# Kernel optimization log

Hardware: AMD Instinct MI355X
Metric: run time of the kernel (lower is better)

The kernel has to match this reference:

```python
"""Hybrid decoder layer: parallel head groups (GLA linear attention + MoBA block-sparse attention)
sharing one combined input projection and one output projection, followed by a PEER
product-key expert-retrieval channel mixer. Both sub-layers are pre-RMSNorm residual.

Inputs:  x (BATCH, SEQ, D_MODEL) float32 plus per-layer parameters stacked on a leading DEPTH axis.
Output:  (BATCH, SEQ, D_MODEL)
"""
import jax, jax.numpy as jnp
from jax import lax

D_MODEL = 1024
BATCH = 4
SEQ = 4096
DEPTH = 1

GLA_HEADS = 4
GLA_DK = 64
GLA_DV = 128
GLA_RANK = 16
GLA_TAU = 16.0
GLA_CHUNK = 64
MOBA_HEADS = 8
MOBA_HD = 64
MOBA_BLOCK = 256
MOBA_TOPK = 3
MOBA_QCHUNK = 64
ROPE_THETA = 10000.0
MIX_WIDTH = GLA_HEADS * GLA_DV + MOBA_HEADS * MOBA_HD
IN_SPLITS = (GLA_HEADS * GLA_DK, GLA_HEADS * GLA_DK, GLA_HEADS * GLA_DV, GLA_HEADS * GLA_DV,
             GLA_RANK, MOBA_HEADS * MOBA_HD, MOBA_HEADS * MOBA_HD, MOBA_HEADS * MOBA_HD)
IN_WIDTH = sum(IN_SPLITS)
PEER_HEADS = 8
PEER_NKEYS = 128
PEER_N = PEER_NKEYS * PEER_NKEYS
PEER_QDIM = 256
PEER_TOPK = 16
PEER_TOKCHUNK = 128
EPS = 1e-6


def rmsnorm(x, w):
    xf = x.astype(jnp.float32)
    y = xf * lax.rsqrt(jnp.mean(xf * xf, axis=-1, keepdims=True) + EPS)
    return (y * w.astype(jnp.float32)).astype(x.dtype)


def rope(x, pos):
    hd = x.shape[-1]
    half = hd // 2
    inv = ROPE_THETA ** (-jnp.arange(half, dtype=jnp.float32) / half)
    ang = pos.astype(jnp.float32)[:, None] * inv[None, :]
    cos, sin = jnp.cos(ang), jnp.sin(ang)
    xf = x.astype(jnp.float32)
    x1, x2 = xf[..., :half], xf[..., half:]
    return jnp.concatenate([x1 * cos - x2 * sin, x2 * cos + x1 * sin], axis=-1).astype(x.dtype)


def to_heads(t, h):
    b, s, _ = t.shape
    return t.reshape(b, s, h, -1).transpose(0, 2, 1, 3)


def from_heads(t):
    b, h, s, d = t.shape
    return t.transpose(0, 2, 1, 3).reshape(b, s, h * d)


def gla_chunked(q, k, v, log_a):
    """Gated linear attention: S_t = diag(a_t) S_{t-1} + k_t^T v_t, o_t = q_t S_t.
    q, k, log_a: (B,H,S,dk) float32; v: (B,H,S,dv) float32."""
    B, H, S, dk = q.shape
    dv = v.shape[-1]
    C = GLA_CHUNK
    nc = S // C
    q, k, g = (t.reshape(B, H, nc, C, dk) for t in (q, k, log_a))
    v = v.reshape(B, H, nc, C, dv)
    b = jnp.cumsum(g, axis=3)
    b_last = b[:, :, :, -1:, :]
    q_d = q * jnp.exp(b) * (dk ** -0.5)
    k_in = k * jnp.exp(-b)
    k_st = k * jnp.exp(b_last - b)
    causal = jnp.tril(jnp.ones((C, C), dtype=bool))
    A = jnp.where(causal, jnp.einsum('bhnid,bhnjd->bhnij', q_d, k_in), 0.0)
    o_intra = jnp.einsum('bhnij,bhnje->bhnie', A, v)
    upd = jnp.einsum('bhncd,bhnce->bhnde', k_st, v)
    decay = jnp.exp(b_last[:, :, :, 0, :])

    def step(state, inp):
        dec, u = inp
        return dec[..., None] * state + u, state

    init = jnp.zeros((B, H, dk, dv), jnp.float32)
    _, s_before = lax.scan(step, init, (jnp.moveaxis(decay, 2, 0), jnp.moveaxis(upd, 2, 0)))
    s_before = jnp.moveaxis(s_before, 0, 2)
    o_inter = jnp.einsum('bhncd,bhnde->bhnce', q_d, s_before)
    return (o_intra + o_inter).reshape(B, H, S, dv)


def moba_attention(q, k, v):
    """MoBA: each query attends causally to its own block plus the top-min(3, #past)
    fully-past blocks ranked by q . mean(k over block); selected blocks are gathered.
    q, k, v: (B,H,S,hd)."""
    B, H, S, hd = q.shape
    Sp = ((S + MOBA_BLOCK - 1) // MOBA_BLOCK) * MOBA_BLOCK
    padw = ((0, 0), (0, 0), (0, Sp - S), (0, 0))
    q, k, v = (jnp.pad(t, padw) for t in (q, k, v))
    nb = Sp // MOBA_BLOCK
    K = min(MOBA_TOPK, nb)
    kb = k.reshape(B, H, nb, MOBA_BLOCK, hd)
    vb = v.reshape(B, H, nb, MOBA_BLOCK, hd)
    kbar = jnp.mean(kb.astype(jnp.float32), axis=3)
    scale = hd ** -0.5
    bi = jnp.arange(B)[:, None, None, None]
    hi = jnp.arange(H)[None, :, None, None]
    nq = Sp // MOBA_QCHUNK

    def one_chunk(c):
        q0 = c * MOBA_QCHUNK
        qc = lax.dynamic_slice_in_dim(q, q0, MOBA_QCHUNK, axis=2)
        blk = q0 // MOBA_BLOCK
        bscore = jnp.einsum('bhqd,bhnd->bhqn', qc.astype(jnp.float32), kbar)
        bscore = jnp.where(jnp.arange(nb) < blk, bscore, -jnp.inf)
        _, idx = lax.top_k(bscore, K)
        valid = jnp.arange(K) < blk
        kg = kb[bi, hi, idx]
        vg = vb[bi, hi, idx]
        s_sel = jnp.einsum('bhqd,bhqkld->bhqkl', qc, kg).astype(jnp.float32) * scale
        s_sel = jnp.where(valid[:, None], s_sel, -jnp.inf)
        k_own = lax.dynamic_index_in_dim(kb, blk, axis=2, keepdims=False)
        v_own = lax.dynamic_index_in_dim(vb, blk, axis=2, keepdims=False)
        s_own = jnp.einsum('bhqd,bhld->bhql', qc, k_own).astype(jnp.float32) * scale
        qpos = q0 + jnp.arange(MOBA_QCHUNK)
        kpos = blk * MOBA_BLOCK + jnp.arange(MOBA_BLOCK)
        s_own = jnp.where(kpos[None, :] <= qpos[:, None], s_own, -jnp.inf)
        logits = jnp.concatenate([s_sel.reshape(B, H, MOBA_QCHUNK, K * MOBA_BLOCK), s_own], axis=-1)
        p = jax.nn.softmax(logits, axis=-1).astype(v.dtype)
        p_sel = p[..., :K * MOBA_BLOCK].reshape(B, H, MOBA_QCHUNK, K, MOBA_BLOCK)
        p_own = p[..., K * MOBA_BLOCK:]
        return (jnp.einsum('bhqkl,bhqkld->bhqd', p_sel, vg)
                + jnp.einsum('bhql,bhld->bhqd', p_own, v_own))

    out = lax.map(one_chunk, jnp.arange(nq))
    out = jnp.moveaxis(out, 0, 2).reshape(B, H, Sp, hd)
    return out[:, :, :S]


def peer_ffn(xn, w_query, subkeys, u_tab, v_tab):
    """PEER: 8 retrieval heads, product keys (2 x 128 sub-keys), top-16 per half ->
    256 candidates -> top-16, softmax gates; expert e adds g_e * v_e * gelu(u_e . x)."""
    B, S, D = xn.shape
    T = B * S
    xt = xn.reshape(T, D)
    q = (xt @ w_query).reshape(T, PEER_HEADS, 2, PEER_QDIM // 2)
    s = jnp.einsum('thpd,hpkd->thpk', q, subkeys).astype(jnp.float32)
    sv, si = lax.top_k(s, PEER_TOPK)
    cand = (sv[:, :, 0, :, None] + sv[:, :, 1, None, :]).reshape(T, PEER_HEADS, PEER_TOPK * PEER_TOPK)
    cand_id = (si[:, :, 0, :, None] * PEER_NKEYS + si[:, :, 1, None, :]).reshape(T, PEER_HEADS, PEER_TOPK * PEER_TOPK)
    top_s, pos = lax.top_k(cand, PEER_TOPK)
    expert = jnp.take_along_axis(cand_id, pos, axis=-1)
    gate = jax.nn.softmax(top_s, axis=-1)
    nchunk = T // PEER_TOKCHUNK

    def apply(args):
        xc, ec, gc = args
        ug = u_tab[ec]
        vg = v_tab[ec]
        act = jax.nn.gelu(jnp.einsum('thkd,td->thk', ug, xc).astype(jnp.float32), approximate=False)
        w = (gc * act).astype(vg.dtype)
        return jnp.einsum('thk,thkd->td', w, vg)

    out = lax.map(apply, (xt.reshape(nchunk, PEER_TOKCHUNK, D),
                          expert.reshape(nchunk, PEER_TOKCHUNK, PEER_HEADS, PEER_TOPK),
                          gate.reshape(nchunk, PEER_TOKCHUNK, PEER_HEADS, PEER_TOPK)))
    return out.reshape(B, S, D)


def setup_inputs(seed: int = 0) -> dict:
    key = jax.random.key(seed)
    ks = jax.random.split(key, 15)
    L, D = DEPTH, D_MODEL
    nrm = jax.random.normal
    return {
        "x": nrm(ks[0], (BATCH, SEQ, D), jnp.float32),
        "norm1_w": 1.0 + 0.02 * nrm(ks[1], (L, D), jnp.float32),
        "w_in": nrm(ks[2], (L, D, IN_WIDTH), jnp.float32) * D ** -0.5,
        "gla_w_alpha": nrm(ks[3], (L, GLA_RANK, GLA_HEADS * GLA_DK), jnp.float32) * GLA_RANK ** -0.5,
        "gla_b_alpha": 0.1 * nrm(ks[4], (L, GLA_HEADS * GLA_DK), jnp.float32),
        "gla_out_norm_w": 1.0 + 0.02 * nrm(ks[5], (L, GLA_DV), jnp.float32),
        "moba_q_norm_w": 1.0 + 0.02 * nrm(ks[6], (L, MOBA_HD), jnp.float32),
        "moba_k_norm_w": 1.0 + 0.02 * nrm(ks[7], (L, MOBA_HD), jnp.float32),
        "mix_scale": 1.0 + 0.02 * nrm(ks[8], (L, MIX_WIDTH), jnp.float32),
        "w_out": nrm(ks[9], (L, MIX_WIDTH, D), jnp.float32) * MIX_WIDTH ** -0.5,
        "norm2_w": 1.0 + 0.02 * nrm(ks[10], (L, D), jnp.float32),
        "peer_w_query": nrm(ks[11], (L, D, PEER_HEADS * PEER_QDIM), jnp.float32) * D ** -0.5,
        "peer_subkeys": nrm(ks[12], (L, PEER_HEADS, 2, PEER_NKEYS, PEER_QDIM // 2), jnp.float32) * (PEER_QDIM // 2) ** -0.5,
        "peer_u": nrm(ks[13], (L, PEER_N, D), jnp.float32) * D ** -0.5,
        "peer_v": nrm(ks[14], (L, PEER_N, D), jnp.float32) * (PEER_HEADS * PEER_TOPK) ** -0.5,
    }


def reference(x, norm1_w, w_in, gla_w_alpha, gla_b_alpha, gla_out_norm_w, moba_q_norm_w,
              moba_k_norm_w, mix_scale, w_out, norm2_w, peer_w_query, peer_subkeys, peer_u, peer_v):
    B, S, _ = x.shape
    pos = jnp.arange(S)
    offsets = []
    acc = 0
    for w in IN_SPLITS[:-1]:
        acc += w
        offsets.append(acc)
    for l in range(DEPTH):
        xn = rmsnorm(x, norm1_w[l])
        proj = xn @ w_in[l]
        gq, gk, gv, ggate, gr, mq, mk, mv = jnp.split(proj, offsets, axis=-1)
        log_a = jax.nn.log_sigmoid((gr @ gla_w_alpha[l] + gla_b_alpha[l]).astype(jnp.float32)) / GLA_TAU
        o_gla = gla_chunked(to_heads(gq, GLA_HEADS).astype(jnp.float32),
                            to_heads(gk, GLA_HEADS).astype(jnp.float32),
                            to_heads(gv, GLA_HEADS).astype(jnp.float32),
                            to_heads(log_a, GLA_HEADS))
        o_gla = from_heads(rmsnorm(o_gla, gla_out_norm_w[l])).astype(x.dtype)
        o_gla = o_gla * jax.nn.silu(ggate)
        qh = rope(rmsnorm(to_heads(mq, MOBA_HEADS), moba_q_norm_w[l]), pos)
        kh = rope(rmsnorm(to_heads(mk, MOBA_HEADS), moba_k_norm_w[l]), pos)
        o_moba = from_heads(moba_attention(qh, kh, to_heads(mv, MOBA_HEADS)))
        mixed = jnp.concatenate([o_gla, o_moba], axis=-1) * mix_scale[l]
        x = x + mixed @ w_out[l]
        x = x + peer_ffn(rmsnorm(x, norm2_w[l]), peer_w_query[l], peer_subkeys[l], peer_u[l], peer_v[l])
    return x
```

## Files before the change

kernel.hip:

```cpp
#include <hip/hip_runtime.h>
#include <hip/hip_cooperative_groups.h>
#include <cstdio>
namespace cg = cooperative_groups;

#define REP0 1
#ifndef SPLIT_GATHER
#define SPLIT_GATHER 2
#endif
#define REPG 1
#define REP4 1
#define REP3 1
#define REP8 1
#define REP9 1
#ifndef MEGA
#define MEGA 1
#endif

typedef unsigned short bf16_t;
typedef short bf16x8 __attribute__((ext_vector_type(8)));
typedef short bf16x4 __attribute__((ext_vector_type(4)));
typedef float f32x4 __attribute__((ext_vector_type(4)));
typedef unsigned u32x4 __attribute__((ext_vector_type(4)));
typedef unsigned u32x2 __attribute__((ext_vector_type(2)));
#define LAS __attribute__((address_space(3)))

constexpr int T_ = 16384, D_ = 1024, S_ = 4096;
constexpr int NPROJ = 3072;
constexpr int C_GQ = 0, C_GK = 256, C_GV = 512, C_GG = 1024, C_MQ = 1536, C_MK = 2048, C_MV = 2560;
constexpr int WIN_LD = 3088;
constexpr float EPS_ = 1e-6f;
constexpr int LDS_BYTES = 131072;
constexpr int NTHR = 512;

constexpr size_t MB = 1024 * 1024;
constexpr size_t WS_WIN = 0, WS_WOUT = 6 * MB, WS_WQ = 8 * MB, WS_U = 12 * MB, WS_V = 44 * MB, WS_XN = 76 * MB,
                 WS_PROJ = 108 * MB, WS_MIXED = 204 * MB, WS_GR = 236 * MB, WS_DECAY = 237 * MB,
                 WS_ROPE = 237 * MB + 256 * 1024, WS_SK = 238 * MB + 256 * 1024, WS_END = 239 * MB;
constexpr size_t OUT_GVT = 0, OUT_MVT = 16 * MB, OUT_KBAR = 32 * MB;

struct Params {
    const float *x, *norm1_w, *w_in, *w_alpha, *b_alpha, *gla_onw, *mqw, *mkw, *mix_scale, *w_out, *norm2_w, *w_query, *subkeys, *peer_u, *peer_v;
    float* out; unsigned char* ws; int ph_lo, ph_hi;
};

__device__ __forceinline__ bf16_t f2bf(float f) { unsigned u = __float_as_uint(f); u += 0x7FFFu + ((u >> 16) & 1u); return (bf16_t)(u >> 16); }
__device__ __forceinline__ float bf2f(bf16_t b) { return __uint_as_float(((unsigned)b) << 16); }
__device__ __forceinline__ unsigned pk2(float lo, float hi) { unsigned r; asm volatile("v_cvt_pk_bf16_f32 %0, %1, %2" : "=v"(r) : "v"(lo), "v"(hi)); return r; }
__device__ __forceinline__ float lo_f(unsigned w) { return __uint_as_float(w << 16); }
__device__ __forceinline__ float hi_f(unsigned w) { return __uint_as_float(w & 0xffff0000u); }
__device__ __forceinline__ void unpack8(const u32x4 w, float* f) { f[0] = lo_f(w.x); f[1] = hi_f(w.x); f[2] = lo_f(w.y); f[3] = hi_f(w.y); f[4] = lo_f(w.z); f[5] = hi_f(w.z); f[6] = lo_f(w.w); f[7] = hi_f(w.w); }
__device__ __forceinline__ float wave_sum(float v) { for (int o = 32; o > 0; o >>= 1) v += __shfl_xor(v, o); return v; }
__device__ __forceinline__ unsigned ordf(float f) { unsigned u = __float_as_uint(f); return (u & 0x80000000u) ? ~u : (u | 0x80000000u); }
__device__ __forceinline__ float unordf(unsigned o) { unsigned u = (o & 0x80000000u) ? (o & 0x7fffffffu) : ~o; return __uint_as_float(u); }
__device__ __forceinline__ bf16x8 as_bf16x8(u32x4 v) { union { u32x4 a; bf16x8 b; } t; t.a = v; return t.b; }
__device__ __forceinline__ bf16x8 as_bf16x8_2(u32x2 lo, u32x2 hi) { union { unsigned a[4]; bf16x8 b; } t; t.a[0] = lo.x; t.a[1] = lo.y; t.a[2] = hi.x; t.a[3] = hi.y; return t.b; }
__device__ __forceinline__ bf16x4 as_bf16x4(u32x2 v) { union { u32x2 a; bf16x4 b; } t; t.a = v; return t.b; }
__device__ __forceinline__ int otid() { int t = threadIdx.x; asm volatile("" : "+v"(t)); return t; }
__device__ __forceinline__ float gelu_erf(float v) {
    const float av = fabsf(v), t = __builtin_amdgcn_rcpf(av * 0.2316418882f + 1.0f);
    float q = t * 0.5307027145f + (-0.7265760135f); q = q * t + 0.7107068705f; q = q * t + (-0.142248368f); q = q * t + 0.127414796f; q = q * t;
    const float e = __builtin_amdgcn_exp2f((v * v) * (-0.72134752044f));
    const float m = v * (q * e);
    return v < 0.f ? m : v - m;
}
#define MFMA32(a, b, c) __builtin_amdgcn_mfma_f32_16x16x32_bf16((a), (b), (c), 0, 0, 0)
#define MFMA16(a, b, c) __builtin_amdgcn_mfma_f32_16x16x16bf16_1k((a), (b), (c), 0, 0, 0)

namespace pg8 {
constexpr int BM = 256, BK = 64, HALF = 128, HTB = HALF * BK * 2, NXCD = 8, WGM = 8;
__device__ __forceinline__ int lds_byte(int r, int c) { const int st = (r >> 4) * 2 + (c >> 5), rr = r & 15, cc = c & 31, ob = rr * 64 + cc * 2; return st * 1024 + (ob ^ (((ob >> 9) & 1) << 5)); }
__device__ __forceinline__ void stage_rc(int b, int& R, int& C) { const int st = b / 1024, sb = b % 1024, swz = sb ^ (((sb >> 9) & 1) << 5); R = (st >> 1) * 16 + swz / 64; C = (st & 1) * 32 + (swz % 64) / 2; }
__device__ __forceinline__ int perm32(int rho) { const int n = rho >> 4, i = rho & 15; return 8 * (i >> 2) + 4 * n + (i & 3); }
struct Unit { int pm, pn; };
struct Gemm { const bf16_t* A; const bf16_t* Bt; int M, N, K; };
struct StaticOrder {
    int nM, nN, nwg, G, c;
    __device__ void init(int M, int N, int G_, int c_) { nM = M / BM; nN = N / BM; nwg = nM * nN; G = G_; c = c_; }
    __device__ bool next(int i, Unit& u) const {
        const long L = (long)i * G + c; if (L >= nwg) return false;
        int wgid = (int)L; { const int q = nwg / NXCD, r = nwg % NXCD, xcd = wgid % NXCD, off = wgid / NXCD; wgid = (xcd < r ? xcd * (q + 1) : r * (q + 1) + (xcd - r) * q) + off; }
        const int nig = WGM * nN, gid = wgid / nig, fm = gid * WGM, gsz = (nM - fm) < WGM ? (nM - fm) : WGM;
        u.pm = fm + ((wgid % nig) % gsz); u.pn = (wgid % nig) / gsz; return true;
    }
};
struct EpiBf16Out {
    static constexpr bool PERM = true;
    bf16_t* O; int ldc;
    __device__ __forceinline__ void operator()(const f32x4 (&acc)[2][2][4][2], const Unit& u, int wr, int wc, int fr, int fq) const {
        const int row0 = u.pm * BM + wr * 64 + fr, col0 = u.pn * BM + wc * 32 + 8 * fq;
#pragma unroll
        for (int ai = 0; ai < 2; ++ai)
#pragma unroll
            for (int m = 0; m < 4; ++m) { bf16_t* rowp = O + (size_t)(row0 + ai * HALF + m * 16) * ldc + col0;
#pragma unroll
                for (int bj = 0; bj < 2; ++bj) { const f32x4 v0 = acc[ai][bj][m][0], v1 = acc[ai][bj][m][1];
                    u32x4 w; w.x = pk2(v0[0], v0[1]); w.y = pk2(v0[2], v0[3]); w.z = pk2(v1[0], v1[1]); w.w = pk2(v1[2], v1[3]);
                    *(u32x4*)(rowp + bj * HALF) = w; } }
    }
};
struct EpiResF32 {
    static constexpr bool PERM = false;
    float* C; const float* R; int ldc;
    __device__ __forceinline__ void operator()(const f32x4 (&acc)[2][2][4][2], const Unit& u, int wr, int wc, int fr, int fq) const {
        const int row0 = u.pm * BM + wr * 64 + fr, col0 = u.pn * BM + wc * 32 + 4 * fq;
#pragma unroll
        for (int ai = 0; ai < 2; ++ai)
#pragma unroll
            for (int m = 0; m < 4; ++m) { const size_t off = (size_t)(row0 + ai * HALF + m * 16) * ldc + col0;
#pragma unroll
                for (int bj = 0; bj < 2; ++bj)
#pragma unroll
                    for (int n = 0; n < 2; ++n) *(f32x4*)(C + off + bj * HALF + n * 16) = acc[ai][bj][m][n] + *(const f32x4*)(R + off + bj * HALF + n * 16); }
    }
};

template <class Epi>
__device__ __forceinline__ void gemm_phase(LAS unsigned char* lds, const Gemm g, const StaticOrder& S, const Epi& E) {
    const int tid = threadIdx.x, wid = __builtin_amdgcn_readfirstlane(tid >> 6), lane = tid & 63, wr = wid >> 2, wc = wid & 3, fr = lane & 15, fq = lane >> 4;
    const int K = g.K, nt = K / BK;
    unsigned voffA[2], voffB[2];
#pragma unroll
    for (int i = 0; i < 2; ++i) { int R, C; stage_rc(tid * 16 + i * 8192, R, C); const int Rb = Epi::PERM ? ((R & ~31) + perm32(R & 31)) : R;
        voffA[i] = (unsigned)(R * K + C) * 2u; voffB[i] = (unsigned)(Rb * K + C) * 2u; }
    const size_t kstep = (size_t)(BK * 2);
    const size_t hstep = (size_t)HALF * K * 2;
    const size_t tstep = 2 * hstep;
    const unsigned ldsw = (unsigned)wid * 1024u;
    const int aoff = lds_byte(wr * 64 + fr, fq * 8), boff = lds_byte(wc * 32 + fr, fq * 8);
#define PG8_SA(b, h) (((b) * 2 + (h)) * HTB)
#define PG8_SB(b, h) ((4 + (b) * 2 + (h)) * HTB)
#define PG8_STAGE(bufoff, gbase, voff) do { _Pragma("unroll") for (int _i = 0; _i < 2; ++_i) \
        __builtin_amdgcn_global_load_lds((const unsigned*)((const char*)(gbase) + (voff)[_i]), (LAS unsigned*)(lds + (bufoff) + ldsw + _i * 8192), 16, 0, 0); } while (0)
#define PG8_LDA(dst, b, h) do { _Pragma("unroll") for (int m = 0; m < 4; ++m) _Pragma("unroll") for (int k = 0; k < 2; ++k) dst[m][k] = *(const LAS bf16x8*)(lds + PG8_SA(b, h) + aoff + m * 2048 + k * 1024); } while (0)
#define PG8_LDB(dst, b, h) do { _Pragma("unroll") for (int n = 0; n < 2; ++n) _Pragma("unroll") for (int k = 0; k < 2; ++k) dst[n][k] = *(const LAS bf16x8*)(lds + PG8_SB(b, h) + boff + n * 2048 + k * 1024); } while (0)
#define PG8_MMA(ai, bj, At, Bt) do { __builtin_amdgcn_s_setprio(1); _Pragma("unroll") for (int m = 0; m < 4; ++m) _Pragma("unroll") for (int n = 0; n < 2; ++n) _Pragma("unroll") for (int k = 0; k < 2; ++k) \
        acc[ai][bj][m][n] = __builtin_amdgcn_mfma_f32_16x16x32_bf16(Bt[n][k], At[m][k], acc[ai][bj][m][n], 0, 0, 0); __builtin_amdgcn_s_setprio(0); } while (0)
#define PG8_WAIT_V(n) asm volatile("s_waitcnt vmcnt(" #n ")" ::: "memory")
#define PG8_WAIT_L(n) asm volatile("s_waitcnt lgkmcnt(" #n ")" ::: "memory")
#define PG8_BAR __builtin_amdgcn_s_barrier()
#define PG8_SCHED __builtin_amdgcn_sched_barrier(0)
    Unit cur, nxt; int ui = 0;
    if (!S.next(0, cur)) return;
    f32x4 acc[2][2][4][2];
#pragma unroll
    for (int a = 0; a < 2; ++a)
#pragma unroll
        for (int b = 0; b < 2; ++b)
#pragma unroll
            for (int m = 0; m < 4; ++m)
#pragma unroll
                for (int n = 0; n < 2; ++n) acc[a][b][m][n] = (f32x4){0.f, 0.f, 0.f, 0.f};
    bf16x8 At[4][2], B0[2][2], B1[2][2];
    const char* cA = (const char*)g.A + (size_t)cur.pm * tstep; const char* cB = (const char*)g.Bt + (size_t)cur.pn * tstep;
    PG8_STAGE(PG8_SB(0, 0), cB, voffB); PG8_STAGE(PG8_SA(0, 0), cA, voffA); PG8_STAGE(PG8_SB(0, 1), cB + hstep, voffB); PG8_STAGE(PG8_SA(0, 1), cA + hstep, voffA);
    if (wr == 1) PG8_BAR;
    PG8_WAIT_V(4); PG8_BAR;
    PG8_STAGE(PG8_SB(1, 0), cB + kstep, voffB); PG8_STAGE(PG8_SA(1, 0), cA + kstep, voffA); PG8_STAGE(PG8_SB(1, 1), cB + hstep + kstep, voffB);
    PG8_WAIT_V(6); PG8_BAR;
    for (;;) {
        const bool has_next = S.next(ui + 1, nxt);
        const char* nA = has_next ? (const char*)g.A + (size_t)nxt.pm * tstep : cA; const char* nB = has_next ? (const char*)g.Bt + (size_t)nxt.pn * tstep : cB;
        for (int t = 0; t < nt; t += 2) {
            const bool last = (t == nt - 2);
            const char* a1 = cA + (size_t)(t + 1) * kstep;
            const char* a2 = last ? nA : cA + (size_t)(t + 2) * kstep; const char* b2 = last ? nB : cB + (size_t)(t + 2) * kstep;
            const char* a3 = a2 + kstep; const char* b3 = b2 + kstep;
            PG8_LDB(B0, 0, 0); PG8_SCHED; PG8_LDA(At, 0, 0); PG8_STAGE(PG8_SA(1, 1), a1 + hstep, voffA);
            PG8_WAIT_L(8); PG8_BAR; PG8_WAIT_L(0); PG8_MMA(0, 0, At, B0); PG8_BAR; PG8_SCHED;
            PG8_LDB(B1, 0, 1); PG8_STAGE(PG8_SB(0, 0), b2, voffB);
// ... 9 lines not shown
            PG8_LDA(At, 1, 1); PG8_STAGE(PG8_SA(1, 0), a3, voffA);
            PG8_BAR; PG8_WAIT_L(0); PG8_MMA(1, 0, At, B0); PG8_BAR; PG8_SCHED;
            PG8_STAGE(PG8_SB(1, 1), b3 + hstep, voffB);
            PG8_WAIT_V(6); PG8_BAR; PG8_MMA(1, 1, At, B1); PG8_BAR;
        }
        E(acc, cur, wr, wc, fr, fq);
        if (!has_next) break;
#pragma unroll
        for (int a = 0; a < 2; ++a)
#pragma unroll
            for (int b = 0; b < 2; ++b)
#pragma unroll
                for (int m = 0; m < 4; ++m)
#pragma unroll
                    for (int n = 0; n < 2; ++n) acc[a][b][m][n] = (f32x4){0.f, 0.f, 0.f, 0.f};
        cur = nxt; cA = nA; cB = nB; ++ui;
    }
    PG8_WAIT_V(0);
    if (wr == 0) PG8_BAR;
    PG8_BAR;
#undef PG8_SA
#undef PG8_SB
#undef PG8_STAGE
#undef PG8_LDA
#undef PG8_LDB
#undef PG8_MMA
#undef PG8_WAIT_V
#undef PG8_WAIT_L
#undef PG8_BAR
#undef PG8_SCHED
}
}

template <bool WITH_GR>
__device__ __forceinline__ void rmsnorm_rows(const float* src, const float* w, bf16_t* dst, float* gr_out, const float* wgrT) {
    const int lane = otid() & 63, wv = blockIdx.x * 8 + (otid() >> 6), nw = gridDim.x * 8;
    f32x4 wv4[4];
#pragma unroll
    for (int j = 0; j < 4; ++j) wv4[j] = *(const f32x4*)(w + j * 256 + lane * 4);
    for (int t = wv; t < T_; t += nw) {
        const float* row = src + (size_t)t * D_;
        f32x4 v[4]; float ss = 0.f;
#pragma unroll
        for (int j = 0; j < 4; ++j) { v[j] = *(const f32x4*)(row + j * 256 + lane * 4); ss += v[j][0] * v[j][0] + v[j][1] * v[j][1] + v[j][2] * v[j][2] + v[j][3] * v[j][3]; }
        ss = wave_sum(ss);
        const float rs = rsqrtf(ss * (1.0f / D_) + EPS_);
#pragma unroll
        for (int j = 0; j < 4; ++j) { v[j] = v[j] * rs * wv4[j];
            u32x2 o; o.x = pk2(v[j][0], v[j][1]); o.y = pk2(v[j][2], v[j][3]);
            *(u32x2*)(dst + (size_t)t * D_ + j * 256 + lane * 4) = o; }
        if (WITH_GR) {
            float pr[16];
#pragma unroll
            for (int r = 0; r < 16; ++r) { float pp = 0.f;
#pragma unroll
                for (int j = 0; j < 4; ++j) { const f32x4 ww = *(const f32x4*)(wgrT + r * 1024 + j * 256 + lane * 4); pp += v[j][0] * ww[0] + v[j][1] * ww[1] + v[j][2] * ww[2] + v[j][3] * ww[3]; }
                pr[r] = pp; }
            const bool b5 = lane & 32, b4 = lane & 16, b3 = lane & 8, b2 = lane & 4;
            float a8[8], a4[4], a2[2], a1;
#pragma unroll
            for (int i = 0; i < 8; ++i) { const float a = b5 ? pr[i + 8] : pr[i], bb = b5 ? pr[i] : pr[i + 8]; a8[i] = a + __shfl_xor(bb, 32); }
#pragma unroll
            for (int i = 0; i < 4; ++i) { const float a = b4 ? a8[i + 4] : a8[i], bb = b4 ? a8[i] : a8[i + 4]; a4[i] = a + __shfl_xor(bb, 16); }
#pragma unroll
            for (int i = 0; i < 2; ++i) { const float a = b3 ? a4[i + 2] : a4[i], bb = b3 ? a4[i] : a4[i + 2]; a2[i] = a + __shfl_xor(bb, 8); }
            { const float a = b2 ? a2[1] : a2[0], bb = b2 ? a2[0] : a2[1]; a1 = a + __shfl_xor(bb, 4); }
            a1 += __shfl_xor(a1, 2); a1 += __shfl_xor(a1, 1);
            const int ridx = ((lane >> 5) & 1) * 8 + ((lane >> 4) & 1) * 4 + ((lane >> 3) & 1) * 2 + ((lane >> 2) & 1);
            if ((lane & 3) == 0) gr_out[(size_t)t * 16 + ridx] = a1;
        }
    }
}

__device__ void phase_prep(const Params& p, unsigned char* shm) {
    const int tid = otid();
    float* wgrT = (float*)shm;
    float* tile = (float*)(shm + 65536);
    for (int idx = tid; idx < 16384; idx += NTHR) { const int k = idx >> 4, r = idx & 15; wgrT[r * 1024 + k] = p.w_in[(size_t)k * WIN_LD + 1536 + r]; }
    __syncthreads();
    rmsnorm_rows<true>(p.x, p.norm1_w, (bf16_t*)(p.ws + WS_XN), (float*)(p.ws + WS_GR), wgrT);
    for (int tl = blockIdx.x; tl < 1536; tl += gridDim.x) {
        const float* src; bf16_t* dst; int ld, kt, ntile, scol;
        if (tl < 768) { src = p.w_in; dst = (bf16_t*)(p.ws + WS_WIN); ld = WIN_LD; kt = tl & 15; ntile = tl >> 4; scol = ntile * 64 + (ntile * 64 >= 1536 ? 16 : 0); }
// ... 140 lines not shown
          qd[dd] = q[dd] * __expf(bb) * 0.125f; ki[dd] = k[dd] * __expf(-bb); kstT[d * 72 + c] = f2bf(k[dd] * __expf(bl - bb)); }
      u32x4 w; w.x = pk2(qd[0], qd[1]); w.y = pk2(qd[2], qd[3]); w.z = pk2(qd[4], qd[5]); w.w = pk2(qd[6], qd[7]); *(u32x4*)qp = w;
      w.x = pk2(ki[0], ki[1]); w.y = pk2(ki[2], ki[3]); w.z = pk2(ki[4], ki[5]); w.w = pk2(ki[6], ki[7]); *(u32x4*)kp = w;
      const bf16_t* vp = proj + (t0 + c) * NPROJ + C_GV + h * 128 + dg * 16;
#pragma unroll
      for (int i = 0; i < 2; ++i) { const u32x4 vv = *(const u32x4*)(vp + i * 8); const int e0 = dg * 16 + i * 8;
          vT[(e0 + 0) * 72 + c] = (bf16_t)(vv.x & 0xffff); vT[(e0 + 1) * 72 + c] = (bf16_t)(vv.x >> 16);
          vT[(e0 + 2) * 72 + c] = (bf16_t)(vv.y & 0xffff); vT[(e0 + 3) * 72 + c] = (bf16_t)(vv.y >> 16);
          vT[(e0 + 4) * 72 + c] = (bf16_t)(vv.z & 0xffff); vT[(e0 + 5) * 72 + c] = (bf16_t)(vv.z >> 16);
          vT[(e0 + 6) * 72 + c] = (bf16_t)(vv.w & 0xffff); vT[(e0 + 7) * 72 + c] = (bf16_t)(vv.w >> 16); }
      if (tid < 64) ((float*)(p.ws + WS_DECAY))[((size_t)bh * 64 + n) * 64 + tid] = expf(g_s[63 * 64 + tid]);
    }
    __syncthreads();
    {
      const int e = tid >> 2, cs = tid & 3;
      bf16_t* dst = (bf16_t*)((unsigned char*)p.out + OUT_GVT) + ((size_t)bh * 128 + e) * S_ + n * 64 + cs * 16;
      *(u32x4*)dst = *(const u32x4*)(vT + e * 72 + cs * 16); *(u32x4*)(dst + 8) = *(const u32x4*)(vT + e * 72 + cs * 16 + 8); }
    {
      f32x4 acc[4];
#pragma unroll
      for (int dt = 0; dt < 4; ++dt) acc[dt] = (f32x4){0.f, 0.f, 0.f, 0.f};
#pragma unroll
      for (int ks = 0; ks < 2; ++ks) { const bf16x8 a = *(const bf16x8*)(vT + (wv * 16 + lr) * 72 + ks * 32 + g * 8);
#pragma unroll
          for (int dt = 0; dt < 4; ++dt) { const bf16x8 bb = *(const bf16x8*)(kstT + (dt * 16 + lr) * 72 + ks * 32 + g * 8); acc[dt] = MFMA32(a, bb, acc[dt]); } }
      float* st = (float*)(p.ws + WS_XN) + ((size_t)bh * 64 + n) * 8192;
#pragma unroll
      for (int dt = 0; dt < 4; ++dt)
#pragma unroll
          for (int j = 0; j < 4; ++j) st[(wv * 16 + g * 4 + j) * 64 + dt * 16 + lr] = acc[dt][j]; }
    __syncthreads();
}

__device__ void phase_mixprep(const Params& p, unsigned char* shm) {
    for (int it = blockIdx.x; it < 1536; it += gridDim.x) { if (it < 512) moba_prep_item(p, shm, it); else gla_local_item(p, shm, it - 512); }
}

__device__ void gla_scan(const Params& p) {
    const int gid = blockIdx.x * NTHR + otid(), gn = gridDim.x * NTHR;
    float* st = (float*)(p.ws + WS_XN); const float* dec = (const float*)(p.ws + WS_DECAY);
    for (int e = gid; e < 16 * 8192; e += gn) {
        const int bh = e >> 13, el = e & 8191, d = el & 63; float s = 0.f;
        for (int n0 = 0; n0 < 64; n0 += 8) { float u[8], dc[8];
#pragma unroll
            for (int k = 0; k < 8; ++k) { u[k] = st[((size_t)bh * 64 + n0 + k) * 8192 + el]; dc[k] = dec[((size_t)bh * 64 + n0 + k) * 64 + d]; }
#pragma unroll
            for (int k = 0; k < 8; ++k) { st[((size_t)bh * 64 + n0 + k) * 8192 + el] = s; s = dc[k] * s + u[k]; } }
    }
}

__device__ void moba_attn_item(const Params& p, unsigned char* shm, int bh, int blk) {
    const int tid = otid(), lane = tid & 63, wv = tid >> 6, g = lane >> 4, lr = lane & 15;
    const int b = bh >> 3, h = bh & 7, q0 = blk * 256;
    const bf16_t* proj = (const bf16_t*)(p.ws + WS_PROJ);
    const bf16_t* mvT = (const bf16_t*)((unsigned char*)p.out + OUT_MVT) + (size_t)bh * 64 * S_;
    const float* kbar = (const float*)((unsigned char*)p.out + OUT_KBAR) + (size_t)bh * 16 * 64;
    bf16_t* Ks = (bf16_t*)shm;
    bf16_t* VTs = (bf16_t*)(shm + 36864);
    unsigned* sel_s = (unsigned*)(shm + 36864 + 34816);
    if (tid == 0) sel_s[256] = 0u;
    if (tid < 64) {
        float aq = fabsf(p.mqw[tid]), ak = fabsf(p.mkw[tid]);
        for (int o = 32; o > 0; o >>= 1) { aq = fmaxf(aq, __shfl_xor(aq, o)); ak = fmaxf(ak, __shfl_xor(ak, o)); }
        if (tid == 0) ((float*)sel_s)[257] = 8.2f * aq * ak * 1.44269504f;
    }
    __syncthreads();
    if (tid < 256) {
// ... 130 lines not shown
#pragma unroll
        for (int jj = 0; jj < 4; ++jj) if (j0 + g * 4 + jj > i0 + lr) at[jj] = 0.f;
        u32x2 aw; aw.x = pk2(at[0], at[1]); aw.y = pk2(at[2], at[3]);
        const bf16x4 ab = as_bf16x4(aw);
#pragma unroll
        for (int et = 0; et < 8; ++et) { const u32x2 vv = *(const u32x2*)(gvT + (size_t)(et * 16 + lr) * S_ + j0 + g * 4); acc[et] = MFMA16(as_bf16x4(vv), ab, acc[et]); }
    }
    float ss = 0.f;
#pragma unroll
    for (int et = 0; et < 8; ++et) ss += acc[et][0] * acc[et][0] + acc[et][1] * acc[et][1] + acc[et][2] * acc[et][2] + acc[et][3] * acc[et][3];
    ss += __shfl_xor(ss, 16); ss += __shfl_xor(ss, 32);
    const float rs = rsqrtf(ss * (1.0f / 128) + EPS_);
    const size_t t = t0 + i0 + lr;
    bf16_t* mixed = (bf16_t*)(p.ws + WS_MIXED) + t * 1024 + h * 128;
#pragma unroll
    for (int et = 0; et < 8; ++et) { const int e0 = et * 16 + g * 4;
        const f32x4 w = *(const f32x4*)(p.gla_onw + e0), sc = *(const f32x4*)(p.mix_scale + h * 128 + e0);
        const u32x2 gw = *(const u32x2*)(proj + t * NPROJ + C_GG + h * 128 + e0);
        const float gt[4] = {lo_f(gw.x), hi_f(gw.x), lo_f(gw.y), hi_f(gw.y)}; float y[4];
#pragma unroll
        for (int j = 0; j < 4; ++j) { const float sl = gt[j] / (1.0f + __expf(-gt[j])); y[j] = acc[et][j] * rs * w[j] * sl * sc[j]; }
        u32x2 o; o.x = pk2(y[0], y[1]); o.y = pk2(y[2], y[3]); *(u32x2*)(mixed + e0) = o; }
}
__device__ void phase_gla_out(const Params& p) {
    const int wg = blockIdx.x * 8 + (otid() >> 6), nw = gridDim.x * 8; int rnd = 0;
    for (int tk = wg; tk < 4096; tk += nw, ++rnd) { const int it = (rnd & 1) ? 3 - (tk & 3) : (tk & 3); gla_out_task(p, tk >> 2, it); }
}

__constant__ unsigned char c_stair[52] = {
    0x00, 0x01, 0x02, 0x03, 0x04, 0x05, 0x06, 0x07, 0x08, 0x09, 0x0a, 0x0b, 0x0c, 0x0d, 0x0e, 0x0f,
    0x10, 0x11, 0x12, 0x13, 0x14, 0x15, 0x16, 0x17, 0x20, 0x21, 0x22, 0x23, 0x24, 0x30, 0x31, 0x32, 0x33,
    0x40, 0x41, 0x42, 0x50, 0x51, 0x60, 0x61, 0x70, 0x71, 0x80, 0x90, 0xa0, 0xb0, 0xc0, 0xd0, 0xe0, 0xf0, 0x00, 0x00};

__device__ void peer_topk_task(const Params& p, unsigned char* shm, int grp, int h, int grp_next, bf16x8 (&qn)[4]) {
    const int lane = otid() & 63, wv = otid() >> 6, g = lane >> 4, lr = lane & 15;
    const bf16_t* sk_s = (const bf16_t*)shm;
    float* sv_s = (float*)(shm + 69632 + wv * 4096);
    int* si_s = (int*)(shm + 69632 + wv * 4096 + 2048);
    const unsigned char* stair_s = (const unsigned char*)(shm + 69632 + 8 * 4096);
    const bf16_t* q = (const bf16_t*)(p.ws + WS_PROJ) + ((size_t)grp * 16 + lr) * 2048 + h * 256;
    const int bp32 = (lane ^ 32) * 4;
#pragma unroll 1
    for (int pp = 0; pp < 2; ++pp) {
        bf16x8 qf[4];
#pragma unroll
        for (int ks = 0; ks < 4; ++ks) qf[ks] = qn[ks];
        {
            const bf16_t* qx = (pp == 0) ? q + 128 : (const bf16_t*)(p.ws + WS_PROJ) + ((size_t)grp_next * 16 + lr) * 2048 + h * 256;
            if (pp == 0 || grp_next >= 0) {
#pragma unroll
                for (int ks = 0; ks < 4; ++ks) qn[ks] = *(const bf16x8*)(qx + ks * 32 + g * 8); }
        }
        unsigned pk[32];
#pragma unroll
        for (int kt = 0; kt < 8; ++kt) { f32x4 a = (f32x4){0.f, 0.f, 0.f, 0.f};
#pragma unroll
            for (int ks = 0; ks < 4; ++ks) a = MFMA32(*(const bf16x8*)(sk_s + (pp * 128 + kt * 16 + lr) * 136 + ks * 32 + g * 8), qf[ks], a);
#pragma unroll
            for (int jj = 0; jj < 4; ++jj) pk[kt * 4 + jj] = (ordf(a[jj]) & ~127u) | (unsigned)(127 - (kt * 16 + g * 4 + jj)); }
        unsigned thr = 0u;
#pragma unroll 1
        for (int r = 0; r < 16; ++r) {
            unsigned dm = pk[0] - thr;
#pragma unroll
            for (int i = 1; i < 32; ++i) dm = max(dm, pk[i] - thr);
            dm = max(dm, (unsigned)__builtin_amdgcn_ds_swizzle((int)dm, 0x401F)); dm = max(dm, (unsigned)__builtin_amdgcn_ds_bpermute(bp32, (int)dm));
            const unsigned mm = dm + thr; thr = mm;
            if (g == 0) { sv_s[(pp * 16 + r) * 16 + lr] = unordf(mm & ~127u); si_s[(pp * 16 + r) * 16 + lr] = 127 - (int)(mm & 127u); }
        }
    }
    __builtin_amdgcn_wave_barrier();
    unsigned cp[13];
#pragma unroll
    for (int mi = 0; mi < 13; ++mi) { const int c = g + 4 * mi; const int ij = stair_s[c];
        const float val = sv_s[(ij >> 4) * 16 + lr] + sv_s[(16 + (ij & 15)) * 16 + lr];
        cp[mi] = (c < 50) ? ((ordf(val) & ~63u) | (unsigned)(63 - c)) : 0u; }
    float ts[16]; int ex[16];
    unsigned cthr = 0u;
#pragma unroll
    for (int r = 0; r < 16; ++r) {
        unsigned dm = cp[0] - cthr;
#pragma unroll
        for (int i = 1; i < 13; ++i) dm = max(dm, cp[i] - cthr);
        dm = max(dm, (unsigned)__builtin_amdgcn_ds_swizzle((int)dm, 0x401F)); dm = max(dm, (unsigned)__builtin_amdgcn_ds_bpermute(bp32, (int)dm));
        const unsigned mm = dm + cthr; cthr = mm;
        const int c = 63 - (int)(mm & 63u); const int ij = stair_s[c];
        ts[r] = sv_s[(ij >> 4) * 16 + lr] + sv_s[(16 + (ij & 15)) * 16 + lr];
        ex[r] = si_s[(ij >> 4) * 16 + lr] * 128 + si_s[(16 + (ij & 15)) * 16 + lr];
    }
    float mx = ts[0];
#pragma unroll
    for (int r = 1; r < 16; ++r) mx = fmaxf(mx, ts[r]);
    float sum = 0.f;
#pragma unroll
    for (int r = 0; r < 16; ++r) { ts[r] = __expf(ts[r] - mx); sum += ts[r]; }
    const float inv = 1.0f / sum;
    if (g == 0) {
        int* eo = (int*)(p.ws + WS_MIXED) + ((size_t)grp * 16 + lr) * 128 + h * 16;
        float* go = (float*)(p.ws + WS_MIXED + 8 * MB) + ((size_t)grp * 16 + lr) * 128 + h * 16;
#pragma unroll
        for (int r = 0; r < 16; r += 4) { *(int4*)(eo + r) = make_int4(ex[r], ex[r + 1], ex[r + 2], ex[r + 3]);
            *(f32x4*)(go + r) = (f32x4){ts[r] * inv, ts[r + 1] * inv, ts[r + 2] * inv, ts[r + 3] * inv}; }
    }
    __builtin_amdgcn_wave_barrier();
}
__device__ void phase_peer_topk(const Params& p, unsigned char* shm) {
    const int tid = otid(), wv = tid >> 6, h = blockIdx.x & 7, slot = blockIdx.x >> 3, nslot = gridDim.x >> 3;
    if (slot >= nslot) return;
    { const bf16_t* sk = (const bf16_t*)(p.ws + WS_SK) + (size_t)h * 2 * 128 * 128; bf16_t* sk_s = (bf16_t*)shm;
      for (int c = tid; c < 4096; c += NTHR) { const int row = c >> 4, part = c & 15; *(u32x4*)(sk_s + row * 136 + part * 8) = *(const u32x4*)(sk + (size_t)row * 128 + part * 8); }
      if (tid < 52) shm[69632 + 8 * 4096 + tid] = c_stair[tid]; }
    __syncthreads();
    bf16x8 qn[4];
    { const int lane = tid & 63, g = lane >> 4, lr = lane & 15; const int grp0 = slot * 8 + wv;
      const bf16_t* q0 = (const bf16_t*)(p.ws + WS_PROJ) + ((size_t)(grp0 < 1024 ? grp0 : 0) * 16 + lr) * 2048 + h * 256;
#pragma unroll
      for (int ks = 0; ks < 4; ++ks) qn[ks] = *(const bf16x8*)(q0 + ks * 32 + g * 8); }
    for (int grp = slot * 8 + wv; grp < 1024; grp += nslot * 8) { const int gnx = grp + nslot * 8; peer_topk_task(p, shm, grp, h, gnx < 1024 ? gnx : -1, qn); }
}

__device__ __forceinline__ void pg_load(const unsigned char* U, const unsigned char* V, int esel, int lbase, int lane, u32x4 (&ur)[4], u32x4 (&vr)[4]) {
#pragma unroll
    for (int k = 0; k < 4; ++k) { const int id = __builtin_amdgcn_readlane(esel, lbase + k); ur[k] = *(const u32x4*)(U + (size_t)id * 1024 + lane * 16); }
#pragma unroll
    for (int k = 0; k < 4; ++k) { const int id = __builtin_amdgcn_readlane(esel, lbase + k); vr[k] = *(const u32x4*)(V + (size_t)id * 1024 + lane * 16); }
}
typedef float f32x2 __attribute__((ext_vector_type(2)));
__device__ __forceinline__ void fp8x16_pk(const u32x4 w, f32x2* f) {
#pragma unroll
    for (int q = 0; q < 4; ++q) { f[q * 2] = __builtin_amdgcn_cvt_pk_f32_fp8((int)w[q], false); f[q * 2 + 1] = __builtin_amdgcn_cvt_pk_f32_fp8((int)w[q], true); }
}
__device__ __forceinline__ void fp8x16(const u32x4 w, float* f) {
#pragma unroll
    for (int q = 0; q < 4; ++q) { const auto lo = __builtin_amdgcn_cvt_pk_f32_fp8((int)w[q], false); const auto hi = __builtin_amdgcn_cvt_pk_f32_fp8((int)w[q], true);
        f[q * 4] = lo[0]; f[q * 4 + 1] = lo[1]; f[q * 4 + 2] = hi[0]; f[q * 4 + 3] = hi[1]; }
}
__device__ __forceinline__ void pg_comp(const u32x4 (&ur)[4], const u32x4 (&vr)[4], const float* xf, float* acc, float gsel, int lbase, int lane) {
    const bool b5 = lane & 32, b4 = lane & 16;
    const int kmine = ((lane >> 5) & 1) * 2 + ((lane >> 4) & 1);
    float d[4];
#pragma unroll
    for (int k = 0; k < 4; ++k) { float uf[16]; fp8x16(ur[k], uf); float s = 0.f;
#pragma unroll
        for (int i = 0; i < 16; ++i) s += uf[i] * xf[i];
        d[k] = s; }
    float r2[2], r1;
#pragma unroll
    for (int i = 0; i < 2; ++i) { const float a = b5 ? d[i + 2] : d[i], bb = b5 ? d[i] : d[i + 2]; r2[i] = a + __shfl_xor(bb, 32); }
    { const float a = b4 ? r2[1] : r2[0], bb = b4 ? r2[0] : r2[1]; r1 = a + __shfl_xor(bb, 16); }
    r1 += __shfl_xor(r1, 8); r1 += __shfl_xor(r1, 4); r1 += __shfl_xor(r1, 2); r1 += __shfl_xor(r1, 1);
    r1 *= (1.0f / 256.0f);
// ... 297 lines not shown
__device__ __forceinline__ void seam(const XcdBarrier& xb, int k) {
    asm volatile("" : "+s"(k));
    if (k < 0) cg::this_grid().sync();
    else xcd_barrier(xb);
}

__global__ void __launch_bounds__(NTHR, 2) fwd_kernel(Params p) {
    extern __shared__ __attribute__((aligned(16))) unsigned char shm[];
    __shared__ uint4 xb_words;
    if (threadIdx.x == 0) xb_words = make_uint4(0u, 0u, 0u, 0u);
    __syncthreads();
    const XcdBarrier xb = xcd_barrier_post((unsigned*)(p.ws + WS_BAR), (volatile LAS unsigned*)&xb_words);
#ifndef PH_MASK
#define PH_MASK 0x7ff
#endif
#define PH_ON(n) ((PH_MASK >> (n)) & 1)
#define PHASE(n) if (PH_ON(n) && (n) >= p.ph_lo && (n) < p.ph_hi && (((n) > p.ph_lo) ? (seam(xb, (n)), true) : true))
    PHASE(0) {
#pragma unroll 1
        for (int rep = 0; rep < REP0; ++rep) { if (rep) cg::this_grid().sync();   phase_prep(p, shm); } }
    PHASE(1) for (int rep = 0; rep < REPG; ++rep) { if (rep) cg::this_grid().sync();   pg8::Gemm gm{(const bf16_t*)(p.ws + WS_XN), (const bf16_t*)(p.ws + WS_WIN), T_, NPROJ, D_}; pg8::StaticOrder so; so.init(T_, NPROJ, gridDim.x, blockIdx.x);
               pg8::EpiBf16Out ep{(bf16_t*)(p.ws + WS_PROJ), NPROJ}; pg8::gemm_phase((LAS unsigned char*)shm, gm, so, ep); }
    PHASE(2) phase_mixprep(p, shm);
    PHASE(3) { gla_scan(p);
#pragma unroll 1
        for (int rep = 0; rep < REP3; ++rep) { if (rep) cg::this_grid().sync();   phase_moba(p, shm); } }
    PHASE(4) {
#pragma unroll 1
        for (int rep = 0; rep < REP4; ++rep) { if (rep) cg::this_grid().sync();   phase_gla_out(p); } }
    PHASE(5) for (int rep = 0; rep < REPG; ++rep) { if (rep) cg::this_grid().sync();   pg8::Gemm gm{(const bf16_t*)(p.ws + WS_MIXED), (const bf16_t*)(p.ws + WS_WOUT), T_, D_, D_}; pg8::StaticOrder so; so.init(T_, D_, gridDim.x, blockIdx.x);
               pg8::EpiResF32 ep{p.out, p.x, D_}; pg8::gemm_phase((LAS unsigned char*)shm, gm, so, ep); }
    PHASE(6) {
#pragma unroll 1
        for (int rep = 0; rep < REP4; ++rep) { if (rep) cg::this_grid().sync();   rmsnorm_rows<false>(p.out, p.norm2_w, (bf16_t*)(p.ws + WS_XN), nullptr, nullptr); } }
    PHASE(7) for (int rep = 0; rep < REPG; ++rep) { if (rep) cg::this_grid().sync();   pg8::Gemm gm{(const bf16_t*)(p.ws + WS_XN), (const bf16_t*)(p.ws + WS_WQ), T_, 2048, D_}; pg8::StaticOrder so; so.init(T_, 2048, gridDim.x, blockIdx.x);
               pg8::EpiBf16Out ep{(bf16_t*)(p.ws + WS_PROJ), 2048}; pg8::gemm_phase((LAS unsigned char*)shm, gm, so, ep); }
    PHASE(8) {
#pragma unroll 1
        for (int rep = 0; rep < REP8; ++rep) { if (rep) cg::this_grid().sync();   phase_peer_topk(p, shm); } }
#if SPLIT_GATHER
#if SPLIT_GATHER == 2
    PHASE(9) phase_peer_u_tok(p);
#else
    PHASE(9) phase_peer_u(p);
#endif
    PHASE(10) phase_peer_v(p);
#else
    PHASE(9) phase_peer_gather(p, p.out);
#endif
}

extern "C" void kernel_launch(void* const* d_in, const int* in_sizes, int n_in, void* d_out, int out_size, void* d_ws, size_t ws_size, hipStream_t stream) {
    static int grid = 0;
    if (grid == 0) {
        int dev = 0, cus = 0, per_cu = 0;
        (void)hipGetDevice(&dev);
        (void)hipDeviceGetAttribute(&cus, hipDeviceAttributeMultiprocessorCount, dev);
        if (hipFuncSetAttribute((const void*)fwd_kernel, hipFuncAttributeMaxDynamicSharedMemorySize, LDS_BYTES) != hipSuccess) fprintf(stderr, "hipFuncSetAttribute failed\n");
        (void)hipOccupancyMaxActiveBlocksPerMultiprocessor(&per_cu, (const void*)fwd_kernel, NTHR, LDS_BYTES);
        if (per_cu < 1) per_cu = 1;
        grid = cus * 1;
        (void)hipGetLastError();
        if (ws_size < WS_END) fprintf(stderr, "workspace too small: %zu\n", ws_size);
    }
    Params p{};
    p.x = (const float*)d_in[0]; p.norm1_w = (const float*)d_in[1]; p.w_in = (const float*)d_in[2]; p.w_alpha = (const float*)d_in[3]; p.b_alpha = (const float*)d_in[4];
    p.gla_onw = (const float*)d_in[5]; p.mqw = (const float*)d_in[6]; p.mkw = (const float*)d_in[7]; p.mix_scale = (const float*)d_in[8]; p.w_out = (const float*)d_in[9];
    p.norm2_w = (const float*)d_in[10]; p.w_query = (const float*)d_in[11]; p.subkeys = (const float*)d_in[12]; p.peer_u = (const float*)d_in[13]; p.peer_v = (const float*)d_in[14];
    p.out = (float*)d_out; p.ws = (unsigned char*)d_ws;
// ... 11 lines not shown
```

Before: 1.022 ms.

## Quantize PEER query projection to int8 with per-row/per-column scales

Switches the PEER query GEMM from bf16 to int8 MFMA. The norm2 rmsnorm now also writes per-token absmax-quantized int8 activations and their scales, and the query weights are quantized per output row during the mixprep phase. The GEMM runs over K/2 bf16-equivalent elements, and a new epilogue rescales the int32 accumulators back to bf16. The aim is to halve operand bandwidth and raise MFMA throughput, at the cost of precision loss in the top-k routing scores. It also removes the query prefetch in peer_topk_task.

```diff
diff --git a/kernel.hip b/kernel.hip
--- a/kernel.hip
+++ b/kernel.hip
@@ -22,6 +22,7 @@
 typedef float f32x4 __attribute__((ext_vector_type(4)));
 typedef unsigned u32x4 __attribute__((ext_vector_type(4)));
 typedef unsigned u32x2 __attribute__((ext_vector_type(2)));
+typedef int i32x4 __attribute__((ext_vector_type(4)));
 #define LAS __attribute__((address_space(3)))
 
 constexpr int T_ = 16384, D_ = 1024, S_ = 4096;
@@ -36,6 +37,7 @@
 constexpr size_t WS_WIN = 0, WS_WOUT = 6 * MB, WS_WQ = 8 * MB, WS_U = 12 * MB, WS_V = 44 * MB, WS_XN = 76 * MB,
                  WS_PROJ = 108 * MB, WS_MIXED = 204 * MB, WS_GR = 236 * MB, WS_DECAY = 237 * MB,
                  WS_ROPE = 237 * MB + 256 * 1024, WS_SK = 238 * MB + 256 * 1024, WS_END = 239 * MB;
+constexpr size_t WS_WQ8 = WS_WIN, WS_SW = WS_WIN + 2 * MB, WS_SX = WS_WIN + 2 * MB + 65536, WS_XQ8 = WS_U + 16 * MB;
 constexpr size_t OUT_GVT = 0, OUT_MVT = 16 * MB, OUT_KBAR = 32 * MB;
 
 struct Params {
@@ -84,7 +86,7 @@
     }
 };
 struct EpiBf16Out {
-    static constexpr bool PERM = true;
+    static constexpr bool PERM = true, I8 = false;
     bf16_t* O; int ldc;
     __device__ __forceinline__ void operator()(const f32x4 (&acc)[2][2][4][2], const Unit& u, int wr, int wc, int fr, int fq) const {
         const int row0 = u.pm * BM + wr * 64 + fr, col0 = u.pn * BM + wc * 32 + 8 * fq;
@@ -99,7 +101,7 @@
     }
 };
 struct EpiResF32 {
-    static constexpr bool PERM = false;
+    static constexpr bool PERM = false, I8 = false;
     float* C; const float* R; int ldc;
     __device__ __forceinline__ void operator()(const f32x4 (&acc)[2][2][4][2], const Unit& u, int wr, int wc, int fr, int fq) const {
         const int row0 = u.pm * BM + wr * 64 + fr, col0 = u.pn * BM + wc * 32 + 4 * fq;
@@ -114,6 +116,29 @@
     }
 };
 
+struct EpiBf16OutI8 {
+    static constexpr bool PERM = true, I8 = true;
+    bf16_t* O; int ldc; const float* sx; const float* sw;
+    __device__ __forceinline__ void operator()(const f32x4 (&acc)[2][2][4][2], const Unit& u, int wr, int wc, int fr, int fq) const {
+        const int row0 = u.pm * BM + wr * 64 + fr, col0 = u.pn * BM + wc * 32 + 8 * fq;
+        f32x4 cs[2][2];
+#pragma unroll
+        for (int bj = 0; bj < 2; ++bj)
+#pragma unroll
+            for (int n = 0; n < 2; ++n) cs[bj][n] = *(const f32x4*)(sw + col0 + bj * HALF + 4 * n);
+#pragma unroll
+        for (int ai = 0; ai < 2; ++ai)
+#pragma unroll
+            for (int m = 0; m < 4; ++m) { const int row = row0 + ai * HALF + m * 16; const float rsx = sx[row]; bf16_t* rowp = O + (size_t)row * ldc + col0;
+#pragma unroll
+                for (int bj = 0; bj < 2; ++bj) { const i32x4 a0 = __builtin_bit_cast(i32x4, acc[ai][bj][m][0]), a1 = __builtin_bit_cast(i32x4, acc[ai][bj][m][1]);
+                    float v[8];
+#pragma unroll
+                    for (int j = 0; j < 4; ++j) { v[j] = (float)a0[j] * rsx * cs[bj][0][j]; v[4 + j] = (float)a1[j] * rsx * cs[bj][1][j]; }
+                    u32x4 w; w.x = pk2(v[0], v[1]); w.y = pk2(v[2], v[3]); w.z = pk2(v[4], v[5]); w.w = pk2(v[6], v[7]);
+                    *(u32x4*)(rowp + bj * HALF) = w; } }
+    }
+};
 template <class Epi>
 __device__ __forceinline__ void gemm_phase(LAS unsigned char* lds, const Gemm g, const StaticOrder& S, const Epi& E) {
     const int tid = threadIdx.x, wid = __builtin_amdgcn_readfirstlane(tid >> 6), lane = tid & 63, wr = wid >> 2, wc = wid & 3, fr = lane & 15, fq = lane >> 4;
@@ -134,7 +159,8 @@
 #define PG8_LDA(dst, b, h) do { _Pragma("unroll") for (int m = 0; m < 4; ++m) _Pragma("unroll") for (int k = 0; k < 2; ++k) dst[m][k] = *(const LAS bf16x8*)(lds + PG8_SA(b, h) + aoff + m * 2048 + k * 1024); } while (0)
 #define PG8_LDB(dst, b, h) do { _Pragma("unroll") for (int n = 0; n < 2; ++n) _Pragma("unroll") for (int k = 0; k < 2; ++k) dst[n][k] = *(const LAS bf16x8*)(lds + PG8_SB(b, h) + boff + n * 2048 + k * 1024); } while (0)
 #define PG8_MMA(ai, bj, At, Bt) do { __builtin_amdgcn_s_setprio(1); _Pragma("unroll") for (int m = 0; m < 4; ++m) _Pragma("unroll") for (int n = 0; n < 2; ++n) _Pragma("unroll") for (int k = 0; k < 2; ++k) \
-        acc[ai][bj][m][n] = __builtin_amdgcn_mfma_f32_16x16x32_bf16(Bt[n][k], At[m][k], acc[ai][bj][m][n], 0, 0, 0); __builtin_amdgcn_s_setprio(0); } while (0)
+        { if constexpr (Epi::I8) acc[ai][bj][m][n] = __builtin_bit_cast(f32x4, __builtin_amdgcn_mfma_i32_16x16x64_i8(__builtin_bit_cast(i32x4, Bt[n][k]), __builtin_bit_cast(i32x4, At[m][k]), __builtin_bit_cast(i32x4, acc[ai][bj][m][n]), 0, 0, 0)); \
+          else acc[ai][bj][m][n] = __builtin_amdgcn_mfma_f32_16x16x32_bf16(Bt[n][k], At[m][k], acc[ai][bj][m][n], 0, 0, 0); } __builtin_amdgcn_s_setprio(0); } while (0)
 #define PG8_WAIT_V(n) asm volatile("s_waitcnt vmcnt(" #n ")" ::: "memory")
 #define PG8_WAIT_L(n) asm volatile("s_waitcnt lgkmcnt(" #n ")" ::: "memory")
 #define PG8_BAR __builtin_amdgcn_s_barrier()
@@ -210,8 +236,8 @@
 }
 }
 
-template <bool WITH_GR>
-__device__ __forceinline__ void rmsnorm_rows(const float* src, const float* w, bf16_t* dst, float* gr_out, const float* wgrT) {
+template <bool WITH_GR, bool WITH_I8 = false>
+__device__ __forceinline__ void rmsnorm_rows(const float* src, const float* w, bf16_t* dst, float* gr_out, const float* wgrT, unsigned* q8 = nullptr, float* sx = nullptr) {
     const int lane = otid() & 63, wv = blockIdx.x * 8 + (otid() >> 6), nw = gridDim.x * 8;
     f32x4 wv4[4];
 #pragma unroll
@@ -227,6 +253,19 @@
         for (int j = 0; j < 4; ++j) { v[j] = v[j] * rs * wv4[j];
             u32x2 o; o.x = pk2(v[j][0], v[j][1]); o.y = pk2(v[j][2], v[j][3]);
             *(u32x2*)(dst + (size_t)t * D_ + j * 256 + lane * 4) = o; }
+        if (WITH_I8) {
+            float am = 0.f;
+#pragma unroll
+            for (int j = 0; j < 4; ++j) am = fmaxf(am, fmaxf(fmaxf(fabsf(v[j][0]), fabsf(v[j][1])), fmaxf(fabsf(v[j][2]), fabsf(v[j][3]))));
+            for (int o = 32; o > 0; o >>= 1) am = fmaxf(am, __shfl_xor(am, o));
+            const float qs = am > 0.f ? 127.0f / am : 0.f;
+#pragma unroll
+            for (int j = 0; j < 4; ++j) { unsigned pkd = 0u;
+#pragma unroll
+                for (int i = 0; i < 4; ++i) { const int qi = (int)rintf(v[j][i] * qs); pkd |= ((unsigned)qi & 0xffu) << (8 * i); }
+                q8[(size_t)t * 256 + j * 64 + lane] = pkd; }
+            if (lane == 0) sx[t] = am * (1.0f / 127.0f);
+        }
         if (WITH_GR) {
             float pr[16];
 #pragma unroll
@@ -433,7 +472,28 @@
     __syncthreads();
 }
 
+__device__ void quant_wq(const Params& p) {
+    const int lane = otid() & 63, wg = blockIdx.x * 8 + (otid() >> 6), nw = gridDim.x * 8;
+    const bf16_t* wq = (const bf16_t*)(p.ws + WS_WQ); unsigned char* w8 = p.ws + WS_WQ8; float* sw = (float*)(p.ws + WS_SW);
+    for (int n = wg; n < 2048; n += nw) {
+        float f[16]; const u32x4* rp = (const u32x4*)(wq + (size_t)n * 1024 + lane * 16); unpack8(rp[0], f); unpack8(rp[1], f + 8);
+        float am = 0.f;
+#pragma unroll
+        for (int i = 0; i < 16; ++i) am = fmaxf(am, fabsf(f[i]));
+        for (int o = 32; o > 0; o >>= 1) am = fmaxf(am, __shfl_xor(am, o));
+        const float qs = am > 0.f ? 127.0f / am : 0.f;
+        u32x4 o4;
+#pragma unroll
+        for (int q = 0; q < 4; ++q) { unsigned pkd = 0u;
+#pragma unroll
+            for (int i = 0; i < 4; ++i) { const int qi = (int)rintf(f[q * 4 + i] * qs); pkd |= ((unsigned)qi & 0xffu) << (8 * i); }
+            o4[q] = pkd; }
+        *(u32x4*)(w8 + (size_t)n * 1024 + lane * 16) = o4;
+        if (lane == 0) sw[n] = am * (1.0f / 127.0f);
+    }
+}
 __device__ void phase_mixprep(const Params& p, unsigned char* shm) {
+    quant_wq(p);
     for (int it = blockIdx.x; it < 1536; it += gridDim.x) { if (it < 512) moba_prep_item(p, shm, it); else gla_local_item(p, shm, it - 512); }
 }
 
@@ -630,7 +690,7 @@
     0x10, 0x11, 0x12, 0x13, 0x14, 0x15, 0x16, 0x17, 0x20, 0x21, 0x22, 0x23, 0x24, 0x30, 0x31, 0x32, 0x33,
     0x40, 0x41, 0x42, 0x50, 0x51, 0x60, 0x61, 0x70, 0x71, 0x80, 0x90, 0xa0, 0xb0, 0xc0, 0xd0, 0xe0, 0xf0, 0x00, 0x00};
 
-__device__ void peer_topk_task(const Params& p, unsigned char* shm, int grp, int h, int grp_next, bf16x8 (&qn)[4]) {
+__device__ void peer_topk_task(const Params& p, unsigned char* shm, int grp, int h) {
     const int lane = otid() & 63, wv = otid() >> 6, g = lane >> 4, lr = lane & 15;
     const bf16_t* sk_s = (const bf16_t*)shm;
     float* sv_s = (float*)(shm + 69632 + wv * 4096);
@@ -642,13 +702,7 @@
     for (int pp = 0; pp < 2; ++pp) {
         bf16x8 qf[4];
 #pragma unroll
-        for (int ks = 0; ks < 4; ++ks) qf[ks] = qn[ks];
-        {
-            const bf16_t* qx = (pp == 0) ? q + 128 : (const bf16_t*)(p.ws + WS_PROJ) + ((size_t)grp_next * 16 + lr) * 2048 + h * 256;
-            if (pp == 0 || grp_next >= 0) {
-#pragma unroll
-                for (int ks = 0; ks < 4; ++ks) qn[ks] = *(const bf16x8*)(qx + ks * 32 + g * 8); }
-        }
+        for (int ks = 0; ks < 4; ++ks) qf[ks] = *(const bf16x8*)(q + pp * 128 + ks * 32 + g * 8);
         unsigned pk[32];
 #pragma unroll
         for (int kt = 0; kt < 8; ++kt) { f32x4 a = (f32x4){0.f, 0.f, 0.f, 0.f};
@@ -709,12 +763,7 @@
       for (int c = tid; c < 4096; c += NTHR) { const int row = c >> 4, part = c & 15; *(u32x4*)(sk_s + row * 136 + part * 8) = *(const u32x4*)(sk + (size_t)row * 128 + part * 8); }
       if (tid < 52) shm[69632 + 8 * 4096 + tid] = c_stair[tid]; }
     __syncthreads();
-    bf16x8 qn[4];
-    { const int lane = tid & 63, g = lane >> 4, lr = lane & 15; const int grp0 = slot * 8 + wv;
-      const bf16_t* q0 = (const bf16_t*)(p.ws + WS_PROJ) + ((size_t)(grp0 < 1024 ? grp0 : 0) * 16 + lr) * 2048 + h * 256;
-#pragma unroll
-      for (int ks = 0; ks < 4; ++ks) qn[ks] = *(const bf16x8*)(q0 + ks * 32 + g * 8); }
-    for (int grp = slot * 8 + wv; grp < 1024; grp += nslot * 8) { const int gnx = grp + nslot * 8; peer_topk_task(p, shm, grp, h, gnx < 1024 ? gnx : -1, qn); }
+    for (int grp = slot * 8 + wv; grp < 1024; grp += nslot * 8) peer_topk_task(p, shm, grp, h);
 }
 
 __device__ __forceinline__ void pg_load(const unsigned char* U, const unsigned char* V, int esel, int lbase, int lane, u32x4 (&ur)[4], u32x4 (&vr)[4]) {
@@ -1078,9 +1127,9 @@
                pg8::EpiResF32 ep{p.out, p.x, D_}; pg8::gemm_phase((LAS unsigned char*)shm, gm, so, ep); }
     PHASE(6) {
 #pragma unroll 1
-        for (int rep = 0; rep < REP4; ++rep) { if (rep) cg::this_grid().sync();   rmsnorm_rows<false>(p.out, p.norm2_w, (bf16_t*)(p.ws + WS_XN), nullptr, nullptr); } }
-    PHASE(7) for (int rep = 0; rep < REPG; ++rep) { if (rep) cg::this_grid().sync();   pg8::Gemm gm{(const bf16_t*)(p.ws + WS_XN), (const bf16_t*)(p.ws + WS_WQ), T_, 2048, D_}; pg8::StaticOrder so; so.init(T_, 2048, gridDim.x, blockIdx.x);
-               pg8::EpiBf16Out ep{(bf16_t*)(p.ws + WS_PROJ), 2048}; pg8::gemm_phase((LAS unsigned char*)shm, gm, so, ep); }
+        for (int rep = 0; rep < REP4; ++rep) { if (rep) cg::this_grid().sync();   rmsnorm_rows<false, true>(p.out, p.norm2_w, (bf16_t*)(p.ws + WS_XN), nullptr, nullptr, (unsigned*)(p.ws + WS_XQ8), (float*)(p.ws + WS_SX)); } }
+    PHASE(7) for (int rep = 0; rep < REPG; ++rep) { if (rep) cg::this_grid().sync();   pg8::Gemm gm{(const bf16_t*)(p.ws + WS_XQ8), (const bf16_t*)(p.ws + WS_WQ8), T_, 2048, D_ / 2}; pg8::StaticOrder so; so.init(T_, 2048, gridDim.x, blockIdx.x);
+               pg8::EpiBf16OutI8 ep{(bf16_t*)(p.ws + WS_PROJ), 2048, (const float*)(p.ws + WS_SX), (const float*)(p.ws + WS_SW)}; pg8::gemm_phase((LAS unsigned char*)shm, gm, so, ep); }
     PHASE(8) {
 #pragma unroll 1
         for (int rep = 0; rep < REP8; ++rep) { if (rep) cg::this_grid().sync();   phase_peer_topk(p, shm); } }
```

New measurement: 1.008 ms. Within noise of the previous version (-1.3%).
